# Kernel optimization log

Hardware: AMD Instinct MI355X
Metric: run time of the kernel (lower is better)

Reference implementation:

```python
"""Hybrid bidirectional encoder trunk: DEPTH post-norm (DeepNorm) layers, layer i uses
token mixer (i mod 3): 0 = bidirectional S5 diagonal complex SSM + GLU, 1 = multi-scale
centred pooling mixer, 2 = grouped-query attention with qk-RMSNorm and 2-D axial rotary
positions. Every layer is followed by a squared-ReLU MLP. Two request groups share weights.
Inputs: x_prompt (BATCH, SEQ, D_MODEL), x_sample (DEC_BATCH, DEC_SEQ, D_MODEL).
Outputs: (y_prompt (BATCH, SEQ, D_MODEL), y_sample (DEC_BATCH, DEC_SEQ, D_MODEL)).
"""
import math
import jax, jax.numpy as jnp
from jax import lax


D_MODEL = 2048
BATCH = 2
SEQ = 4096
DEPTH = 4
DEC_BATCH = 8
DEC_SEQ = 4096

N_MIXERS = 3
N_LAYERS_A = len(range(0, DEPTH, N_MIXERS))
N_LAYERS_B = len(range(1, DEPTH, N_MIXERS))
N_LAYERS_C = len(range(2, DEPTH, N_MIXERS))
S5_GROUP_CH = 16
S5_GROUPS = D_MODEL // S5_GROUP_CH
S5_STATE = 64
S5_DT_MIN = 1e-3
S5_DT_MAX = 1e-1
POOL_WINDOWS = (2, 4, 8, 16)
POOL_GROUPS = len(POOL_WINDOWS)
POOL_GROUP_CH = D_MODEL // POOL_GROUPS
HEAD_DIM = 128
N_HEADS = D_MODEL // HEAD_DIM
N_KV_HEADS = 4
GQA_GROUP = N_HEADS // N_KV_HEADS
QKV_DIM = (N_HEADS + 2 * N_KV_HEADS) * HEAD_DIM
Q_BLOCK = 128
GRID_W = 64
ROPE_THETA = 10000.0
ROPE_FREQS = HEAD_DIM // 4
D_FF = 4 * D_MODEL
DEEPNORM_ALPHA = (2 * DEPTH) ** 0.25
DEEPNORM_BETA = (8 * DEPTH) ** -0.25
LN_EPS = 1e-5
RMS_EPS = 1e-6


def _layer_norm(x, g, b):
    xf = x.astype(jnp.float32)
    mu = jnp.mean(xf, axis=-1, keepdims=True)
    xc = xf - mu
    var = jnp.mean(xc * xc, axis=-1, keepdims=True)
    y = xc * lax.rsqrt(var + LN_EPS) * g.astype(jnp.float32) + b.astype(jnp.float32)
    return y.astype(x.dtype)


def _rms_norm(x, g):
    xf = x.astype(jnp.float32)
    y = xf * lax.rsqrt(jnp.mean(xf * xf, axis=-1, keepdims=True) + RMS_EPS) * g.astype(jnp.float32)
    return y.astype(x.dtype)


def _axial_rope_tables(seq_len):
    rows = seq_len // GRID_W
    row = jnp.repeat(jnp.arange(rows, dtype=jnp.float32), GRID_W)
    col = jnp.broadcast_to(jnp.arange(GRID_W, dtype=jnp.float32), (rows, GRID_W)).reshape(-1)
    inv_freq = jnp.power(ROPE_THETA, -jnp.arange(ROPE_FREQS, dtype=jnp.float32) / ROPE_FREQS)
    ang = jnp.stack([row[:, None] * inv_freq, col[:, None] * inv_freq], axis=1)
    return jnp.cos(ang)[:, None], jnp.sin(ang)[:, None]


def _apply_axial_rope(x, cos, sin):
    b, l, h, _ = x.shape
    xr = x.astype(jnp.float32).reshape(b, l, h, 2, 2, ROPE_FREQS)
    x1 = xr[..., 0, :]
    x2 = xr[..., 1, :]
    out = jnp.stack([x1 * cos - x2 * sin, x2 * cos + x1 * sin], axis=-2)
    return out.reshape(x.shape).astype(x.dtype)


def _ssm_combine(left, right):
    a1, b1 = left
    a2, b2 = right
    return a1 * a2, a2 * b1 + b2


def _s5_mixer(x, a_re, a_im, log_step, b_re, b_im, c_re, c_im, d_skip, w_out, w_gate):
    bsz, seq_len, _ = x.shape
    f32 = jnp.float32
    u = x.astype(f32)
    ug = u.reshape(bsz, seq_len, S5_GROUPS, S5_GROUP_CH)
    y = d_skip.astype(f32) * u
    for direction in range(2):
        lam = lax.complex(jnp.minimum(a_re[direction].astype(f32), -1e-4), a_im[direction].astype(f32))
        dt = jnp.exp(log_step[direction].astype(f32))[:, None]
        lam_bar = jnp.exp(lam * dt)
        b = lax.complex(b_re[direction].astype(f32), b_im[direction].astype(f32))
        b_bar = ((lam_bar - 1.0) / lam)[..., None] * b
        bu = lax.complex(jnp.einsum('blgp,gnp->blgn', ug, jnp.real(b_bar)),
                         jnp.einsum('blgp,gnp->blgn', ug, jnp.imag(b_bar)))
        a_seq = jnp.broadcast_to(lam_bar, (1, seq_len) + lam_bar.shape)
        _, h = lax.associative_scan(_ssm_combine, (a_seq, bu), reverse=(direction == 1), axis=1)
        yc = (jnp.einsum('blgn,gpn->blgp', jnp.real(h), c_re[direction].astype(f32))
              - jnp.einsum('blgn,gpn->blgp', jnp.imag(h), c_im[direction].astype(f32)))
        y = y + yc.reshape(bsz, seq_len, D_MODEL)
    g = jax.nn.gelu(y)
    out = (g @ w_out.astype(f32)) * jax.nn.sigmoid(g @ w_gate.astype(f32))
    return out.astype(x.dtype)


def _pool_mixer(x, pool_w, pool_scale):
    bsz, seq_len, _ = x.shape
    xf = x.astype(jnp.float32)
    cs = jnp.concatenate([jnp.zeros((bsz, 1, D_MODEL), jnp.float32), jnp.cumsum(xf, axis=1)], axis=1)
    t = jnp.arange(seq_len)
    pooled = []
    for gi, w in enumerate(POOL_WINDOWS):
        lo = jnp.clip(t - w // 2, 0, seq_len)
        hi = jnp.clip(t + w // 2, 0, seq_len)
        csg = cs[..., gi * POOL_GROUP_CH:(gi + 1) * POOL_GROUP_CH]
        cnt = (hi - lo).astype(jnp.float32)[None, :, None]
        pooled.append((csg[:, hi] - csg[:, lo]) / cnt)
    p = jnp.stack(pooled, axis=2) - xf.reshape(bsz, seq_len, POOL_GROUPS, POOL_GROUP_CH)
    out = jnp.einsum('blgc,gcd->blgd', p, pool_w.astype(jnp.float32)).reshape(bsz, seq_len, D_MODEL)
    out = out * pool_scale.astype(jnp.float32)
    return out.astype(x.dtype)


def _attention_mixer(x, cos, sin, w_qkv, q_norm, k_norm, w_o):
    bsz, seq_len, _ = x.shape
    qkv = x @ w_qkv
    q, k, v = jnp.split(qkv, [N_HEADS * HEAD_DIM, (N_HEADS + N_KV_HEADS) * HEAD_DIM], axis=-1)
    q = q.reshape(bsz, seq_len, N_HEADS, HEAD_DIM)
    k = k.reshape(bsz, seq_len, N_KV_HEADS, HEAD_DIM)
    v = v.reshape(bsz, seq_len, N_KV_HEADS, HEAD_DIM)
    q = _apply_axial_rope(_rms_norm(q, q_norm), cos, sin)
    k = _apply_axial_rope(_rms_norm(k, k_norm), cos, sin)
    n_blk = seq_len // Q_BLOCK
    qb = q.reshape(bsz, n_blk, Q_BLOCK, N_KV_HEADS, GQA_GROUP, HEAD_DIM).transpose(1, 0, 3, 4, 2, 5)
    scale = HEAD_DIM ** -0.5

    def attend(q_blk):
        s = jnp.einsum('bkgqd,bskd->bkgqs', q_blk, k).astype(jnp.float32) * scale
        p = jax.nn.softmax(s, axis=-1).astype(v.dtype)
        return jnp.einsum('bkgqs,bskd->bkgqd', p, v)

    o = lax.map(attend, qb)
    o = o.transpose(1, 0, 4, 2, 3, 5).reshape(bsz, seq_len, D_MODEL)
    return o @ w_o


def _sq_relu_mlp(x, w1, w2):
    h = jax.nn.relu(x @ w1)
    return (h * h) @ w2


def _encoder(x, s5_a_re, s5_a_im, s5_log_step, s5_b_re, s5_b_im, s5_c_re, s5_c_im, s5_d,
             s5_w_out, s5_w_gate, pool_w, pool_scale, attn_w_qkv, attn_q_norm, attn_k_norm,
             attn_w_o, ln1_g, ln1_b, ln2_g, ln2_b, mlp_w1, mlp_w2):
    cos, sin = _axial_rope_tables(x.shape[1])
    for i in range(DEPTH):
        kind = i % N_MIXERS
        j = i // N_MIXERS
        if kind == 0:
            h = _s5_mixer(x, s5_a_re[j], s5_a_im[j], s5_log_step[j], s5_b_re[j], s5_b_im[j],
                          s5_c_re[j], s5_c_im[j], s5_d[j], s5_w_out[j], s5_w_gate[j])
        elif kind == 1:
            h = _pool_mixer(x, pool_w[j], pool_scale[j])
        else:
            h = _attention_mixer(x, cos, sin, attn_w_qkv[j], attn_q_norm[j], attn_k_norm[j], attn_w_o[j])
        x = _layer_norm(DEEPNORM_ALPHA * x + h, ln1_g[i], ln1_b[i])
        x = _layer_norm(DEEPNORM_ALPHA * x + _sq_relu_mlp(x, mlp_w1[i], mlp_w2[i]), ln2_g[i], ln2_b[i])
    return x


def setup_inputs(seed: int = 0) -> dict:
    key = jax.random.key(seed)
    ks = jax.random.split(key, 32)
    f32 = jnp.float32

    def nrm(k, shape, std):
        return std * jax.random.normal(k, shape, f32)

    n_idx = jnp.arange(S5_STATE, dtype=f32)
    a_shape = (N_LAYERS_A, 2, S5_GROUPS, S5_STATE)
    return {
        'x_prompt': nrm(ks[0], (BATCH, SEQ, D_MODEL), 1.0),
        'x_sample': nrm(ks[1], (DEC_BATCH, DEC_SEQ, D_MODEL), 1.0),
        's5_a_re': -0.5 + nrm(ks[2], a_shape, 0.01),
        's5_a_im': math.pi * n_idx + nrm(ks[3], a_shape, 0.01),
        's5_log_step': jax.random.uniform(ks[4], (N_LAYERS_A, 2, S5_GROUPS), f32,
                                          math.log(S5_DT_MIN), math.log(S5_DT_MAX)),
        's5_b_re': nrm(ks[5], (N_LAYERS_A, 2, S5_GROUPS, S5_STATE, S5_GROUP_CH), (2 * S5_GROUP_CH) ** -0.5),
        's5_b_im': nrm(ks[6], (N_LAYERS_A, 2, S5_GROUPS, S5_STATE, S5_GROUP_CH), (2 * S5_GROUP_CH) ** -0.5),
        's5_c_re': nrm(ks[7], (N_LAYERS_A, 2, S5_GROUPS, S5_GROUP_CH, S5_STATE), 0.5 ** 0.5),
        's5_c_im': nrm(ks[8], (N_LAYERS_A, 2, S5_GROUPS, S5_GROUP_CH, S5_STATE), 0.5 ** 0.5),
        's5_d': nrm(ks[9], (N_LAYERS_A, D_MODEL), 1.0),
        's5_w_out': nrm(ks[10], (N_LAYERS_A, D_MODEL, D_MODEL), D_MODEL ** -0.5 * DEEPNORM_BETA),
        's5_w_gate': nrm(ks[11], (N_LAYERS_A, D_MODEL, D_MODEL), D_MODEL ** -0.5),
        'pool_w': nrm(ks[12], (N_LAYERS_B, POOL_GROUPS, POOL_GROUP_CH, POOL_GROUP_CH),
                      POOL_GROUP_CH ** -0.5 * DEEPNORM_BETA),
        'pool_scale': 1.0 + nrm(ks[13], (N_LAYERS_B, D_MODEL), 0.02),
        'attn_w_qkv': nrm(ks[14], (N_LAYERS_C, D_MODEL, QKV_DIM), D_MODEL ** -0.5),
        'attn_q_norm': 1.0 + nrm(ks[15], (N_LAYERS_C, HEAD_DIM), 0.02),
        'attn_k_norm': 1.0 + nrm(ks[16], (N_LAYERS_C, HEAD_DIM), 0.02),
        'attn_w_o': nrm(ks[17], (N_LAYERS_C, D_MODEL, D_MODEL), D_MODEL ** -0.5 * DEEPNORM_BETA),
        'ln1_g': 1.0 + nrm(ks[18], (DEPTH, D_MODEL), 0.02),
        'ln1_b': nrm(ks[19], (DEPTH, D_MODEL), 0.02),
        'ln2_g': 1.0 + nrm(ks[20], (DEPTH, D_MODEL), 0.02),
        'ln2_b': nrm(ks[21], (DEPTH, D_MODEL), 0.02),
        'mlp_w1': nrm(ks[22], (DEPTH, D_MODEL, D_FF), D_MODEL ** -0.5),
        'mlp_w2': nrm(ks[23], (DEPTH, D_FF, D_MODEL), D_FF ** -0.5 * DEEPNORM_BETA),
    }


def reference(x_prompt, x_sample, s5_a_re, s5_a_im, s5_log_step, s5_b_re, s5_b_im, s5_c_re,
              s5_c_im, s5_d, s5_w_out, s5_w_gate, pool_w, pool_scale, attn_w_qkv, attn_q_norm,
              attn_k_norm, attn_w_o, ln1_g, ln1_b, ln2_g, ln2_b, mlp_w1, mlp_w2):
    y_prompt = _encoder(x_prompt, s5_a_re, s5_a_im, s5_log_step, s5_b_re, s5_b_im, s5_c_re,
                        s5_c_im, s5_d, s5_w_out, s5_w_gate, pool_w, pool_scale, attn_w_qkv,
                        attn_q_norm, attn_k_norm, attn_w_o, ln1_g, ln1_b, ln2_g, ln2_b,
                        mlp_w1, mlp_w2)
    y_sample = _encoder(x_sample, s5_a_re, s5_a_im, s5_log_step, s5_b_re, s5_b_im, s5_c_re,
                        s5_c_im, s5_d, s5_w_out, s5_w_gate, pool_w, pool_scale, attn_w_qkv,
                        attn_q_norm, attn_k_norm, attn_w_o, ln1_g, ln1_b, ln2_g, ln2_b,
                        mlp_w1, mlp_w2)
    return (y_prompt, y_sample)
```

## Files before the change

### kernel.hip

```cpp
#include <hip/hip_runtime.h>
#include <hip/hip_cooperative_groups.h>
#include <cstdio>
#include <cstdint>
namespace cg = cooperative_groups;
#ifndef WGM_DOWN
#define WGM_DOWN 4
#endif
#ifndef WGM_UP
#define WGM_UP 8
#endif
#ifndef WGM_OTHER
#define WGM_OTHER 4
#endif
#ifndef LAZY_SCHED
#define LAZY_SCHED 0
#endif
#ifndef EMIT_ON
#define EMIT_ON 0
#endif

#define LAS __attribute__((address_space(3)))
typedef unsigned short bf16_t;
typedef short bf16x8 __attribute__((ext_vector_type(8)));
typedef short s16x4 __attribute__((ext_vector_type(4)));
// ... 239 lines not shown
    PG8_WAIT_V(6); PG8_BAR;
  }
  for (;;) {
    const bool has_next = S.next(ui + 1, nxt);
    const size_t naoff = has_next ? (size_t)nxt.pm * tstepA + (size_t)(nxt.pn >> g.pnShift) * g.pnStrideA : aoffu;
    const char* nA1 = g.A + naoff; const char* nA2 = g.A2 + naoff; const char* nB = has_next ? g.Bt + (size_t)nxt.pn * tstepB : cB;
    for (int t = 0; t < nt; t += 2) {
      const bool last = (t == nt - 2);
      const char* a1 = ktile_ptr(cA1, cA2, t + 1, ksplit, kstepA);
      const char* a2 = last ? ktile_ptr(nA1, nA2, 0, ksplit, kstepA) : ktile_ptr(cA1, cA2, t + 2, ksplit, kstepA);
      const char* a3 = last ? ktile_ptr(nA1, nA2, 1, ksplit, kstepA) : ktile_ptr(cA1, cA2, t + 3, ksplit, kstepA);
      const char* b2 = last ? nB : cB + (size_t)(t + 2) * kstepB; const char* b3 = b2 + kstepB;
      PG8_LDB(B0, 0, 0); PG8_LDB(B1, 0, 1); PG8_SCHED; PG8_LDA(At, 0, 0); PG8_STAGE(PG8_SA(1, 1), a1 + hstepA, voffA);
      PG8_WAIT_V(8); PG8_WAIT_L(0); PG8_BAR; PG8_MMA(0, 0, At, B0); PG8_MMA(0, 1, At, B1); PG8_BAR; PG8_SCHED;
      PG8_LDA(At, 0, 1); PG8_STAGE(PG8_SB(0, 0), b2, voffB); PG8_STAGE(PG8_SB(0, 1), b2 + hstepB, voffB); PG8_STAGE(PG8_SA(0, 0), a2, voffA);
      PG8_WAIT_V(8); PG8_WAIT_L(0); PG8_BAR; PG8_MMA(1, 0, At, B0); PG8_MMA(1, 1, At, B1); PG8_BAR; PG8_SCHED;
      PG8_LDB(B0, 1, 0); PG8_LDB(B1, 1, 1); PG8_SCHED; PG8_LDA(At, 1, 0); PG8_STAGE(PG8_SA(0, 1), a2 + hstepA, voffA);
      PG8_WAIT_V(8); PG8_WAIT_L(0); PG8_BAR; PG8_MMA(0, 0, At, B0); PG8_MMA(0, 1, At, B1); PG8_BAR; PG8_SCHED;
      PG8_LDA(At, 1, 1); PG8_STAGE(PG8_SB(1, 0), b3, voffB); PG8_STAGE(PG8_SB(1, 1), b3 + hstepB, voffB); PG8_STAGE(PG8_SA(1, 0), a3, voffA);
      PG8_WAIT_V(8); PG8_WAIT_L(0); PG8_BAR; PG8_MMA(1, 0, At, B0); PG8_MMA(1, 1, At, B1); PG8_BAR; PG8_SCHED;
    }
    if (wr == 0) PG8_BAR;
    gemm_epilogue(g, acc, cur, wr, wc, fr, fq, lane);
    if (!has_next) break;
#pragma unroll
    for (int a = 0; a < 2; ++a)
#pragma unroll
      for (int b = 0; b < 2; ++b)
#pragma unroll
        for (int m = 0; m < 4; ++m)
#pragma unroll
          for (int n = 0; n < 2; ++n) acc[a][b][m][n] = (f32x4){0.f, 0.f, 0.f, 0.f};
    cur = nxt; cA1 = nA1; cA2 = nA2; cB = nB; aoffu = naoff; ++ui;
    if (wr == 1) PG8_BAR;
  }
  PG8_WAIT_V(0);
  PG8_BAR;
#undef PG8_SA
#undef PG8_SB
#undef PG8_STAGE
#undef PG8_LDA
#undef PG8_LDB
#undef PG8_MMA
#undef PG8_WAIT_V
#undef PG8_WAIT_L
#undef PG8_BAR
#undef PG8_SCHED
}
}

namespace att {
constexpr int D = 128, NW = 8, QBLK = 32, KVBLK = 64;
constexpr float SCALE = 0.088388347648318440f, THR = 8.f;
constexpr int LDQ = QKVD, LDK = 128, LDO = DM;
constexpr size_t SHM_V = KVBLK * D * 2, SHM_K = KVBLK * D * 2, SHM_ATTN = 2 * SHM_V + 2 * SHM_K + NW * 64 * 4;
#define KSWZ(row, colB) ((row) * 256 + ((colB) ^ (((row) & 7) << 4)))
#define SBAR() __builtin_amdgcn_sched_barrier(0)
__device__ __forceinline__ int crow(int r, int hi) { return (r & 3) + 8 * (r >> 2) + 4 * hi; }
__device__ __forceinline__ bf16x8 ld8(const bf16_t* p) { return *reinterpret_cast<const bf16x8*>(p); }
__device__ __forceinline__ void partialSM(f32x16& p0, f32x16& p1, float& m_reg, float& mn, float& alpha) {
  constexpr float C = SCALE * 1.4426950408889634f;
  float pmax = p0[0];
#pragma unroll
  for (int r = 1; r < 16; ++r) pmax = fmaxf(pmax, p0[r]);
#pragma unroll
  for (int r = 0; r < 16; ++r) pmax = fmaxf(pmax, p1[r]);
  { auto rr = __builtin_amdgcn_permlane32_swap(__float_as_uint(pmax), __float_as_uint(pmax), false, false);
    pmax = fmaxf(__uint_as_float(rr[0]), __uint_as_float(rr[1])); }
  if (__builtin_expect(__all(pmax - m_reg <= THR / SCALE), 1)) { mn = m_reg; alpha = 1.f; }
  else { mn = fmaxf(m_reg, pmax); alpha = __builtin_amdgcn_exp2f((m_reg - mn) * C); m_reg = mn; }
  float mnC = -mn * C;
#pragma unroll
  for (int r = 0; r < 16; ++r) p0[r] = fmaf(p0[r], C, mnC);
#pragma unroll
  for (int r = 0; r < 16; ++r) p1[r] = fmaf(p1[r], C, mnC);
#pragma unroll
  for (int r = 0; r < 16; ++r) p0[r] = __builtin_amdgcn_exp2f(p0[r]);
}
__device__ __forceinline__ void finishSM(f32x16& p0, f32x16& p1, float alpha, float& l_reg, bf16x8& pa0, bf16x8& pa1, bf16x8& pa2, bf16x8& pa3) {
#pragma unroll
  for (int r = 0; r < 16; ++r) p1[r] = __builtin_amdgcn_exp2f(p1[r]);
  float ps = 0;
#pragma unroll
  for (int r = 0; r < 16; ++r) ps += p0[r];
#pragma unroll
  for (int r = 0; r < 16; ++r) ps += p1[r];
  { auto rr = __builtin_amdgcn_permlane32_swap(__float_as_uint(ps), __float_as_uint(ps), false, false);
    ps = __uint_as_float(rr[0]) + __uint_as_float(rr[1]); }
  l_reg = l_reg * alpha + ps;
#define PK4(P, BASE, OUT) do { unsigned a0 = cvt_pk_bf16(P[BASE + 0], P[BASE + 1]), a1 = cvt_pk_bf16(P[BASE + 2], P[BASE + 3]);   \
    unsigned b0 = cvt_pk_bf16(P[BASE + 4], P[BASE + 5]), b1 = cvt_pk_bf16(P[BASE + 6], P[BASE + 7]);                              \
    auto r0 = __builtin_amdgcn_permlane32_swap(a0, b0, false, false); auto r1 = __builtin_amdgcn_permlane32_swap(a1, b1, false, false); \
    u32x4 w = {r0[0], r1[0], r0[1], r1[1]}; OUT = *reinterpret_cast<bf16x8*>(&w); } while (0)
  PK4(p0, 0, pa0); PK4(p0, 8, pa1); PK4(p1, 0, pa2); PK4(p1, 8, pa3);
#undef PK4
}
__device__ __forceinline__ void qkt(f32x16& p0, f32x16& p1, const bf16_t* Ks, const bf16x8* qr, int r32, int hi) {
  p0 = f32x16{}; p1 = f32x16{};
#pragma unroll
  for (int d0 = 0; d0 < 8; ++d0) { int cb = (d0 * 16 + hi * 8) * 2;
    bf16x8 b0 = *reinterpret_cast<const bf16x8*>((const char*)Ks + KSWZ(r32, cb));
    bf16x8 b1 = *reinterpret_cast<const bf16x8*>((const char*)Ks + KSWZ(32 + r32, cb));
    p0 = __builtin_amdgcn_mfma_f32_32x32x16_bf16(b0, qr[d0], p0, 0, 0, 0);
    p1 = __builtin_amdgcn_mfma_f32_32x32x16_bf16(b1, qr[d0], p1, 0, 0, 0); }
}
__device__ __forceinline__ int v_st(int k, int c) { const int kk = (k & ~0xC) | ((k & 4) << 1) | ((k & 8) >> 1); return ((kk >> 3) * 4 + (c >> 5)) * 512 + ((kk & 7) * 32 + (c & 31)) * 2; }
__device__ __forceinline__ int v_rd_base(int lane) { return ((lane & 3) << 3) | (((lane >> 2) & 3) << 6) | (((lane >> 4) & 1) << 5) | (((lane >> 5) & 1) << 8); }
// ... 163 lines not shown
#pragma unroll
    for (int k = 0; k < 8; ++k) PWs[tid + 512 * k] = pw[k]; }
  __syncthreads();
  { const int dir = tid >> 8, d = (tid >> 4) & 15, pp = tid & 15; float acc[16];
#pragma unroll
    for (int q = 0; q < 16; ++q) acc[q] = 0.f;
    for (int n = 0; n < 64; ++n) { const f32x2 c = Cc[(dir * 16 + pp) * 64 + n], w = PWs[(dir * 64 + n) * 32 + d];
      const float Wr = c.x * w.x - c.y * w.y, Wi = c.x * w.y + c.y * w.x;
#pragma unroll
      for (int q = 0; q < 16; ++q) { const f32x2 b = Bb[(dir * 64 + n) * 16 + q]; acc[q] += Wr * b.x - Wi * b.y; } }
#pragma unroll
    for (int q = 0; q < 16; ++q) Kt[((dir * 16 + d) * 16 + pp) * 16 + q] = acc[q]; }
  __syncthreads();
  bf16_t* Mout = (bf16_t*)(p.ws + WS_MIX + 32 * MiB); bf16_t* Mst = (bf16_t*)(p.ws + WS_MIX + 16 * MiB);
  for (int it = 0; it < 16; ++it) { const int id = it * 512 + tid, row_l = id >> 6, cgp = id & 63, t = 8 * hf + (row_l >> 4), pp = row_l & 15; float v[8];
    if (cgp < 32) { const int tp = cgp >> 1, q0 = (cgp & 1) * 8;
#pragma unroll
      for (int e = 0; e < 8; ++e) { const int q = q0 + e; float x = 0.f;
        if (tp <= t) x += Kt[((0 * 16 + (t - tp)) * 16 + pp) * 16 + q];
        if (tp >= t) x += Kt[((1 * 16 + (tp - t)) * 16 + pp) * 16 + q];
        if (tp == t && pp == q) x += p.s5_d[j * DM + g * 16 + pp];
        v[e] = x; }
    } else { const int kk0 = (cgp - 32) * 8, dir = kk0 >> 7, n0 = (kk0 & 127) >> 1, slot = 15 + (dir == 0 ? t + 1 : 16 - t);
#pragma unroll
      for (int e = 0; e < 8; ++e) { const int n = n0 + (e >> 1), ri = e & 1; const f32x2 c = Cc[(dir * 16 + pp) * 64 + n], w = PWs[(dir * 64 + n) * 32 + slot];
        v[e] = ri == 0 ? (c.x * w.x - c.y * w.y) : -(c.x * w.y + c.y * w.x); } }
    u32x4 w4; w4.x = cvt_pk_bf16(v[0], v[1]); w4.y = cvt_pk_bf16(v[2], v[3]); w4.z = cvt_pk_bf16(v[4], v[5]); w4.w = cvt_pk_bf16(v[6], v[7]);
    *(u32x4*)(Mout + ((size_t)(g * 256 + t * 16 + pp)) * 512 + cgp * 8) = w4; }
  for (int it = 0; it < 8; ++it) { const int id = it * 512 + tid, row_l = id >> 5, cgp = id & 31, dir = hf, ri = row_l & 1, n = row_l >> 1, tp = cgp >> 1, q0 = (cgp & 1) * 8;
    const f32x2 w = PWs[(dir * 64 + n) * 32 + (dir == 0 ? 15 - tp : tp)]; float v[8];
#pragma unroll
    for (int e = 0; e < 8; ++e) { const f32x2 b = Bb[(dir * 64 + n) * 16 + q0 + e]; v[e] = ri == 0 ? (w.x * b.x - w.y * b.y) : (w.x * b.y + w.y * b.x); }
    u32x4 w4; w4.x = cvt_pk_bf16(v[0], v[1]); w4.y = cvt_pk_bf16(v[2], v[3]); w4.z = cvt_pk_bf16(v[4], v[5]); w4.w = cvt_pk_bf16(v[6], v[7]);
    *(u32x4*)(Mst + ((size_t)(g * 256 + dir * 128 + row_l)) * 256 + cgp * 8) = w4; }
  __syncthreads();
}

__device__ __forceinline__ void phase_prep(const Ctx& cx, const Params& p, int layer, float* L) {
  const int kind = layer % 3, j = layer / 3;
  if (kind == 0) { for (int it = cx.bid; it < 256; it += cx.G) s5_prep_item(cx, L, p, j, it >> 1, it & 1); }
  cvt_job(cx, L, p.w1 + (size_t)layer * DM * DFF, (bf16_t*)(p.ws + WS_W1T), DM, DFF, DM, 0, LAZY_SCHED ? p.ln1g + layer * DM : nullptr, p.ln1b + layer * DM, (float*)(p.ws + WS_CG), (float*)(p.ws + WS_CG) + DFF);
  cvt_job(cx, L, p.w2 + (size_t)layer * DFF * DM, (bf16_t*)(p.ws + WS_W2T), DFF, DM, DFF, 0);
  if (kind == 0) {
    cvt_job(cx, L, p.s5_wout + (size_t)j * DM * DM, (bf16_t*)(p.ws + WS_MIX), DM, DM, DM, 1);
    cvt_job(cx, L, p.s5_wgate + (size_t)j * DM * DM, (bf16_t*)(p.ws + WS_MIX), DM, DM, DM, 2);
  } else if (kind == 1) {
    for (int gi = 0; gi < 4; ++gi) cvt_job(cx, L, p.pool_w + (size_t)gi * 512 * 512, (bf16_t*)(p.ws + WS_MIX) + (size_t)gi * 512 * 512, 512, 512, 512, 0);
  } else {
    cvt_job(cx, L, p.wqkv, (bf16_t*)(p.ws + WS_MIX), DM, QKVD, DM, 0);
    cvt_job(cx, L, p.wo, (bf16_t*)(p.ws + WS_MIX + 12 * MiB), DM, DM, DM, 0);
  }
}

__device__ __forceinline__ void phase_scan(const Ctx& cx, const Params& p, int j) {
  const int lane = cx.tid_() & 63, wave = cx.tid_() >> 6;
  const bf16_t* S = (const bf16_t*)(p.ws + WS_R); bf16_t* H = (bf16_t*)(p.ws + WS_R + 320 * MiB);
  for (int item = wave * cx.G + cx.bid; item < NBATCH * 128; item += 8 * cx.G) {
    const int g = item & 127, b = item >> 7;
    const f32x2 lamF = ((const f32x2*)(p.ws + WS_PW))[(((size_t)(j * 2 + 0) * 128 + g) * 64 + lane) * 32 + 31];
    const f32x2 lamB = ((const f32x2*)(p.ws + WS_PW))[(((size_t)(j * 2 + 1) * 128 + g) * 64 + lane) * 32 + 31];
    f32x2 hF = {0.f, 0.f}, hB = {0.f, 0.f};
    const unsigned* Sb = (const unsigned*)(S + (size_t)b * 256 * 32768 + g * 256 + 2 * lane);
    unsigned* Hb = (unsigned*)(H + (size_t)b * 256 * 32768 + g * 256 + 2 * lane);
    unsigned sF[8], sB[8];
#pragma unroll
    for (int e = 0; e < 8; ++e) { sF[e] = Sb[(size_t)e * 16384]; sB[e] = Sb[(size_t)(255 - e) * 16384 + 64]; }
    for (int c0 = 0; c0 < 256; c0 += 8) {
      unsigned nF[8], nB[8]; const int c1 = (c0 + 8 < 256) ? c0 + 8 : c0;
#pragma unroll
      for (int e = 0; e < 8; ++e) { nF[e] = Sb[(size_t)(c1 + e) * 16384]; nB[e] = Sb[(size_t)(255 - c1 - e) * 16384 + 64]; }
#pragma unroll
      for (int e = 0; e < 8; ++e) { const int cF = c0 + e, cB = 255 - c0 - e;
        Hb[(size_t)cF * 16384] = cvt_pk_bf16(hF.x, hF.y); Hb[(size_t)cB * 16384 + 64] = cvt_pk_bf16(hB.x, hB.y);
        const float sfx = __uint_as_float(sF[e] << 16), sfy = __uint_as_float(sF[e] & 0xffff0000u), sbx = __uint_as_float(sB[e] << 16), sby = __uint_as_float(sB[e] & 0xffff0000u);
        const float fr_ = lamF.x * hF.x - lamF.y * hF.y + sfx, fi_ = lamF.x * hF.y + lamF.y * hF.x + sfy; hF.x = fr_; hF.y = fi_;
        const float br_ = lamB.x * hB.x - lamB.y * hB.y + sbx, bi_ = lamB.x * hB.y + lamB.y * hB.x + sby; hB.x = br_; hB.y = bi_; }
#pragma unroll
      for (int e = 0; e < 8; ++e) { sF[e] = nF[e]; sB[e] = nB[e]; }
    }
  }
}

#ifndef LN_REPS
#define LN_REPS 1
#endif
__device__ __forceinline__ void phase_ln(const Ctx& cx, const Params& p, const float* gam, const float* bet, bool final_, bool s5lay, bool dummy_in) {
 for (int rep = 0; rep < LN_REPS; ++rep) { const bool dummy = dummy_in || rep > 0; if (rep > 0) final_ = false;
  const int lane = cx.tid_() & 63, gw = cx.bid * 8 + (cx.tid_() >> 6), nw = cx.G * 8;
  if (!dummy) for (int i = cx.bid * 512 + cx.tid_(); i < 2 * DFF; i += cx.G * 512) ((float*)(p.ws + WS_CG))[i] = 0.f;
  f32x2* ST = (f32x2*)(p.ws + (dummy ? WS_R + 480 * MiB : WS_ST));
  int row = gw; f32x4 v[8], g4[8], b4[8];
#pragma unroll
  for (int k = 0; k < 8; ++k) { g4[k] = ((const f32x4*)gam)[k * 64 + lane]; b4[k] = ((const f32x4*)bet)[k * 64 + lane]; }
  { const f32x4* xr = (const f32x4*)(p.X + (size_t)min(row, MTOK - 1) * DM);
#pragma unroll
    for (int k = 0; k < 8; ++k) v[k] = xr[k * 64 + lane]; }
  while (row < MTOK) {
    const int nrow = row + nw; f32x4 nv[8];
    { const f32x4* xn = (const f32x4*)(p.X + (size_t)min(nrow, MTOK - 1) * DM);
#pragma unroll
      for (int k = 0; k < 8; ++k) nv[k] = xn[k * 64 + lane]; }
    u32x2* xb0 = (u32x2*)(p.ws + (dummy ? WS_R + 320 * MiB : WS_XB)); u32x2* xb = xb0 + (size_t)row * (DM / 4);
    f32x4* xo = dummy ? (f32x4*)(p.ws + WS_R) + (size_t)row * (DM / 4) : (f32x4*)(p.X + (size_t)row * DM);
    float s = 0.f, q = 0.f;
#pragma unroll
    for (int k = 0; k < 8; ++k) { s += (v[k][0] + v[k][1]) + (v[k][2] + v[k][3]); q += (v[k][0] * v[k][0] + v[k][1] * v[k][1]) + (v[k][2] * v[k][2] + v[k][3] * v[k][3]); }
#pragma unroll
    for (int o = 32; o >= 1; o >>= 1) { const float s2 = __int_as_float(__builtin_amdgcn_ds_bpermute((lane ^ o) << 2, __float_as_int(s))), q2 = __int_as_float(__builtin_amdgcn_ds_bpermute((lane ^ o) << 2, __float_as_int(q))); s += s2; q += q2; }
    const float mean = s * (1.0f / DM); const float rstd = rsqrtf(fmaxf(q * (1.0f / DM) - mean * mean, 0.f) + LN_EPS);
    if (lane == 0) { ST[row] = (f32x2){mean, rstd}; if (!dummy) { float z0; asm volatile("v_mov_b32 %0, 0" : "=v"(z0)); ((f32x2*)(p.ws + WS_ACC))[row] = (f32x2){z0, z0}; } }
#pragma unroll
    for (int k = 0; k < 8; ++k) {
      const f32x4 o = ((v[k] - mean) * rstd) * g4[k] + b4[k];
      if (final_) xo[k * 64 + lane] = o;
      else { u32x2 w; w.x = cvt_pk_bf16(o[0], o[1]); w.y = cvt_pk_bf16(o[2], o[3]);
        if (s5lay) { const unsigned ch = (unsigned)(k * 64 + lane) * 4u; xb0[((size_t)(row >> 4) * 32768 + (ch >> 4) * 256 + (row & 15) * 16 + (ch & 15)) >> 2] = w; }
        else xb[k * 64 + lane] = w; } }
#pragma unroll
    for (int k = 0; k < 8; ++k) v[k] = nv[k];
    row = nrow;
  }
 }
}

__device__ __forceinline__ f32x4 ldbf4(const u32x2* p) { const u32x2 u = *p; return (f32x4){__uint_as_float(u.x << 16), __uint_as_float(u.x & 0xffff0000u), __uint_as_float(u.y << 16), __uint_as_float(u.y & 0xffff0000u)}; }
__device__ __forceinline__ void phase_poolpre(const Ctx& cx, const Params& p) {
  const int tid = cx.tid_(); const int gi = tid >> 7, w2 = 1 << gi;
  u32x2* P = (u32x2*)(p.ws + WS_R);
  for (int it = cx.bid; it < NBATCH * 128; it += cx.G) {
    const int b = it >> 7, t0 = (it & 127) * 32;
    const u32x2* xb = (const u32x2*)(p.ws + WS_XB) + (size_t)b * SEQ * (DM / 4) + tid;
    f32x4 s = {0.f, 0.f, 0.f, 0.f};
    for (int k = -w2; k < w2; ++k) { const int tt = t0 + k; const float m = (tt >= 0 && tt < SEQ) ? 1.f : 0.f; const int tc = min(max(tt, 0), SEQ - 1); s += ldbf4(xb + (size_t)tc * (DM / 4)) * m; }
    for (int i0 = 0; i0 < 32; i0 += 8) {
      f32x4 c[8], ad[8], sb[8];
#pragma unroll
      for (int e = 0; e < 8; ++e) { const int t = t0 + i0 + e; c[e] = ldbf4(xb + (size_t)t * (DM / 4));
        const int ta = t + w2, ts = t - w2; const float ma = ta < SEQ ? 1.f : 0.f, ms = ts >= 0 ? 1.f : 0.f;
        ad[e] = ldbf4(xb + (size_t)min(ta, SEQ - 1) * (DM / 4)) * ma; sb[e] = ldbf4(xb + (size_t)max(ts, 0) * (DM / 4)) * ms; }
#pragma unroll
      for (int e = 0; e < 8; ++e) { const int t = t0 + i0 + e; const int lo = max(t - w2, 0), hi = min(t + w2, SEQ); const float inv = 1.0f / (float)(hi - lo);
        const f32x4 o = s * inv - c[e]; u32x2 w; w.x = cvt_pk_bf16(o[0], o[1]); w.y = cvt_pk_bf16(o[2], o[3]); P[((size_t)b * SEQ + t) * (DM / 4) + tid] = w;
        s += ad[e] - sb[e]; }
    }
  }
}

__device__ __forceinline__ void phase_rope(const Ctx& cx, const Params& p, bool dummy) {
  const int lane = cx.tid_() & 63, gw = cx.bid * 8 + (cx.tid_() >> 6), nw = cx.G * 8;
  const int hsel = lane >> 5, li = lane & 31, s = li >> 4, fp = li & 15, e0 = s * 64 + 2 * fp, e1 = e0 + 32;
  const f32x2 qa = *(const f32x2*)(p.qnorm + e0), qb = *(const f32x2*)(p.qnorm + e1), ka = *(const f32x2*)(p.knorm + e0), kb = *(const f32x2*)(p.knorm + e1);
  const f32x4* RT = (const f32x4*)(p.ws + WS_ROPE);
  bf16_t* QKV = (bf16_t*)(p.ws + WS_R); bf16_t* Kc = (bf16_t*)(p.ws + WS_R + 400 * MiB); bf16_t* Vc = (bf16_t*)(p.ws + WS_R + 440 * MiB);
  for (int tok = gw; tok < MTOK; tok += nw) {
    const int t = tok & (SEQ - 1); const int pos = s == 0 ? (t >> 6) : (t & 63); const f32x4 cs = RT[pos * 16 + fp];
    bf16_t* row = QKV + (size_t)tok * QKVD;
    unsigned ua[10], ub[10];
    const u32x4 vv = *(const u32x4*)(row + 2560 + (lane >> 4) * 128 + (lane & 15) * 8);
#pragma unroll
    for (int i = 0; i < 10; ++i) { const int hd = 2 * i + hsel; ua[i] = *(const unsigned*)(row + hd * 128 + e0); ub[i] = *(const unsigned*)(row + hd * 128 + e1); }
#pragma unroll
    for (int i = 0; i < 10; ++i) {
      const int hd = 2 * i + hsel; bf16_t* orow_ = (i < 8) ? row + hd * 128 : Kc + ((size_t)((tok >> 12) * 4 + (hd - 16)) * SEQ + t) * 128;
      unsigned* p0 = (unsigned*)(orow_ + e0); unsigned* p1 = (unsigned*)(orow_ + e1);
      const unsigned u0 = ua[i], u1 = ub[i];
      const float x1a = __uint_as_float(u0 << 16), x1b = __uint_as_float(u0 & 0xffff0000u), x2a = __uint_as_float(u1 << 16), x2b = __uint_as_float(u1 & 0xffff0000u);
      float ss = (x1a * x1a + x1b * x1b) + (x2a * x2a + x2b * x2b);
#pragma unroll
      for (int o = 16; o >= 1; o >>= 1) ss += __int_as_float(__builtin_amdgcn_ds_bpermute((lane ^ o) << 2, __float_as_int(ss)));
      const float r = rsqrtf(ss * (1.0f / 128.0f) + RMS_EPS); const bool isq = hd < 16;
      const float y1a = x1a * r * (isq ? qa.x : ka.x), y1b = x1b * r * (isq ? qa.y : ka.y), y2a = x2a * r * (isq ? qb.x : kb.x), y2b = x2b * r * (isq ? qb.y : kb.y);
      const float o1a = y1a * cs[0] - y2a * cs[1], o2a = y2a * cs[0] + y1a * cs[1], o1b = y1b * cs[2] - y2b * cs[3], o2b = y2b * cs[2] + y1b * cs[3];
      if (!dummy || o1a == 1.2345e30f) { *p0 = cvt_pk_bf16(o1a, o1b); *p1 = cvt_pk_bf16(o2a, o2b); }
    }
    *(u32x4*)(Vc + ((size_t)((tok >> 12) * 4 + (lane >> 4)) * SEQ + t) * 128 + (lane & 15) * 8) = vv;
  }
}

__device__ __forceinline__ void phase_attn(const Ctx& cx, const Params& p, char* lds) {
  const bf16_t* QKV = (const bf16_t*)(p.ws + WS_R); bf16_t* O = (bf16_t*)(p.ws + WS_R + 240 * MiB);
  const int G = cx.G, c = cx.bid;
  for (int r = 0;; ++r) {
    int pair, unit;
    if (G == 256) { if (r >= 10) break; const int xcd = c & 7, idx = c >> 3; pair = xcd * 5 + (r >> 1); unit = (r & 1) * 32 + idx; }
    else { const int L = r * G + c; if (L >= 2560) break; pair = L >> 6; unit = L & 63; }
    const int b = pair >> 2, kvh = pair & 3, hq = kvh * 4 + (unit >> 4), qb = unit & 15;
    const bf16_t* Qp = QKV + ((size_t)b * SEQ + qb * 256) * QKVD + hq * 128;
    const bf16_t* Kp = (const bf16_t*)(p.ws + WS_R + 400 * MiB) + (size_t)pair * SEQ * 128;
    const bf16_t* Vp = (const bf16_t*)(p.ws + WS_R + 440 * MiB) + (size_t)pair * SEQ * 128;
    bf16_t* Op = O + ((size_t)b * SEQ + qb * 256) * DM + hq * 128;
    att::attn_dense_body(Qp, Kp, Vp, Op, SEQ, lds, cx);
    __syncthreads();
  }
}


#define XB_TMO      128
#define XB_XCNT(j)  (256  + 64 * (j))
#define XB_XSUB(j)  (1280 + 64 * (j))
#define XB_XGEN(j)  (2304 + 64 * (j))
#define XB_TOP      3328
#define XB_TOPGEN   3392
#define XCD_BAR_WORDS 3456
#define XB_SPIN_CAP (1u << 22)
__device__ __forceinline__ unsigned xb_ld(unsigned* p)              { return __hip_atomic_load(p, __ATOMIC_RELAXED, __HIP_MEMORY_SCOPE_AGENT); }
__device__ __forceinline__ unsigned xb_add(unsigned* p, unsigned v) { return __hip_atomic_fetch_add(p, v, __ATOMIC_RELAXED, __HIP_MEMORY_SCOPE_AGENT); }
__device__ __forceinline__ unsigned xb_xcc_id() { return (unsigned)__builtin_amdgcn_s_getreg((3 << 11) | 20) & 0xFu; }
#define XB_SPIN(cond, bar) do { unsigned _sp = 0; while (cond) { __builtin_amdgcn_s_sleep(1); \
    if ((++_sp & 255u) == 0u) { if (xb_ld(&(bar)[XB_TMO])) break; if (_sp > XB_SPIN_CAP) { atomicAdd(&(bar)[XB_TMO], 1u); break; } } } } while (0)
__device__ __forceinline__ void xcd_barrier_complete(unsigned* bar, unsigned x, unsigned G, unsigned& nloc, unsigned& nx) {
  unsigned sum, cnt, mine, sp = 0u;
  for (;;) {
    sum = 0u; cnt = 0u; mine = 0u;
#pragma unroll
    for (unsigned j = 0; j < 16; ++j) { const unsigned c = xb_ld(&bar[XB_XCNT(j)]); sum += c; cnt += (c > 0u) ? 1u : 0u; mine = (j == x) ? c : mine; }
    if (sum == G) break;
    __builtin_amdgcn_s_sleep(1);
    if ((++sp & 255u) == 0u) { if (xb_ld(&bar[XB_TMO])) break; if (sp > XB_SPIN_CAP) { atomicAdd(&bar[XB_TMO], 1u); break; } }
  }
  nloc = mine > 0u ? mine : 1u; nx = cnt > 0u ? cnt : 1u;
}
__device__ __forceinline__ void xcd_barrier(const Ctx& cx, unsigned* bar, volatile LAS unsigned* st) {
  asm volatile("s_waitcnt vmcnt(0)" ::: "memory");
  __syncthreads();
  if (cx.tid_() == 0) {
    const unsigned x = xb_xcc_id();
    __builtin_amdgcn_s_waitcnt(0);
    unsigned nloc = st[0], nx = st[1];
    if (nloc == 0u) { xcd_barrier_complete(bar, x, (unsigned)cx.G, nloc, nx); st[0] = nloc; st[1] = nx; }
    const unsigned old = xb_add(&bar[XB_XSUB(x)], 1u);
    const unsigned gen = old / nloc;
    if (old + 1u == (gen + 1u) * nloc) {
      __builtin_amdgcn_fence(__ATOMIC_RELEASE, "agent");
      asm volatile("s_waitcnt vmcnt(0)" ::: "memory");
      const unsigned og = xb_add(&bar[XB_TOP], 1u);
      const unsigned tg = og / nx;
      if (og + 1u == (tg + 1u) * nx) xb_add(&bar[XB_TOPGEN], 1u);
      else XB_SPIN(xb_ld(&bar[XB_TOPGEN]) == tg, bar);
      __builtin_amdgcn_fence(__ATOMIC_ACQUIRE, "agent");
      xb_add(&bar[XB_XGEN(x)], 1u);
      asm volatile("s_waitcnt vmcnt(0)" ::: "memory");
    } else {
      XB_SPIN(xb_ld(&bar[XB_XGEN(x)]) == gen, bar);
      __builtin_amdgcn_fence(__ATOMIC_ACQUIRE, "agent");
      asm volatile("s_waitcnt vmcnt(0)" ::: "memory");
    }
  }
  __syncthreads();
}

enum { T_PRE = 0, T_PREP, T_S5G1, T_SCAN, T_S5G2, T_GLU, T_LN1, T_UP, T_DOWN, T_LN2, T_POOLPRE, T_POOLG, T_QKV, T_ROPE, T_ATT, T_WO };

constexpr int NSTEPS = LAZY_SCHED ? 31 : 32;
#ifndef PROBE_MASK
#define PROBE_MASK 0
#endif


__device__ __forceinline__ void run_step(const Ctx& cx, const Params& p, int type, int layer, unsigned char* lds, bool dummy) {
  using namespace pg8;
  unsigned char* ws = p.ws;
  const int j = layer / 3;
  bool is_gemm = false; pg8::GemmDesc g;
  g.A = nullptr; g.A2 = nullptr; g.Bt = nullptr; g.rowStrideA = DM * 2; g.ldbBytes = DM * 2; g.pnStrideA = 0; g.pnShift = 0; g.chunked = 0; g.ksplit = 1 << 20; g.nt = 32; g.nM = MTOK / 256; g.nN = 8;
  g.mode = 0; g.out = nullptr; g.ldc = DM; g.lnsel = 0; g.flags = 0; g.layer = layer; g.wgm = WGM_OTHER;
  switch (type) {
    case T_PRE: phase_pre(cx, p); break;
    case T_PREP: phase_prep(cx, p, layer, (float*)lds); break;
    case T_S5G1: is_gemm = true; g.A = (const char*)(ws + WS_XB); g.A2 = g.A; g.Bt = (const char*)(ws + WS_MIX + 16 * MiB); g.rowStrideA = 65536; g.ldbBytes = 512; g.pnStrideA = 512;
      g.nt = 4; g.nM = 10; g.nN = 128; g.mode = 0; g.out = ws + WS_R; g.ldc = 32768; break;
    case T_SCAN: phase_scan(cx, p, j); break;
    case T_S5G2: is_gemm = true; g.A = (const char*)(ws + WS_XB); g.A2 = (const char*)(ws + WS_R + 320 * MiB); g.Bt = (const char*)(ws + WS_MIX + 32 * MiB); g.rowStrideA = 65536; g.ldbBytes = 1024; g.pnStrideA = 512;
      g.ksplit = 4; g.nt = 8; g.nM = 10; g.nN = 128; g.mode = 2; g.out = ws + WS_R + 480 * MiB; g.ldc = 32768; break;
    case T_GLU: is_gemm = true; g.A = (const char*)(ws + WS_R + 480 * MiB); g.A2 = g.A; g.Bt = (const char*)(ws + WS_MIX); g.chunked = 1; g.nN = 16; g.mode = 5; g.out = p.X; if (layer > 0) { g.flags = F_LN_STATS | (EMIT_ON ? F_EMIT : 0); g.lnsel = 2; } else g.flags = F_XIN | (EMIT_ON ? F_EMIT : 0); break;
    case T_LN1: phase_ln(cx, p, p.ln1g + layer * DM, p.ln1b + layer * DM, false, false, dummy); break;
    case T_UP: is_gemm = true; g.A = (const char*)(ws + WS_XB); g.A2 = g.A; g.Bt = (const char*)(ws + WS_W1T); g.nN = 32; g.mode = 1; g.out = ws + WS_R; g.ldc = DFF; g.wgm = WGM_UP; g.flags = LAZY_SCHED ? (F_LN_ACC | F_FOLD) : 0; break;
    case T_DOWN: is_gemm = true; g.A = (const char*)(ws + WS_R); g.A2 = g.A; g.Bt = (const char*)(ws + WS_W2T); g.rowStrideA = DFF * 2; g.ldbBytes = DFF * 2; g.nt = 128; g.mode = 3; g.out = p.X; g.wgm = WGM_DOWN; g.flags = LAZY_SCHED ? F_LN_ACC : F_LN_STATS; g.lnsel = 1; break;
    case T_LN2: phase_ln(cx, p, p.ln2g + layer * DM, p.ln2b + layer * DM, layer == 3, layer == 2, dummy);
      if (!LAZY_SCHED && layer < 3) { __syncthreads(); phase_prep(cx, p, layer + 1, (float*)lds); } break;
    case T_POOLPRE: phase_poolpre(cx, p); break;
    case T_POOLG: is_gemm = true; g.A = (const char*)(ws + WS_R); g.A2 = g.A; g.Bt = (const char*)(ws + WS_MIX); g.ldbBytes = 1024; g.pnStrideA = 1024; g.pnShift = 1; g.nt = 8; g.mode = 4; g.out = p.X; g.flags = F_CSCALE | F_LN_STATS | (EMIT_ON ? F_EMIT : 0); g.lnsel = 2; break;
    case T_QKV: is_gemm = true; g.A = (const char*)(ws + WS_XB); g.A2 = g.A; g.Bt = (const char*)(ws + WS_MIX); g.nN = 12; g.mode = 0; g.out = ws + WS_R; g.ldc = QKVD; break;
    case T_ROPE: phase_rope(cx, p, dummy); break;
    case T_ATT: phase_attn(cx, p, (char*)lds); break;
    case T_WO: is_gemm = true; g.A = (const char*)(ws + WS_R + 240 * MiB); g.A2 = g.A; g.Bt = (const char*)(ws + WS_MIX + 12 * MiB); g.mode = 3; g.out = p.X; g.flags = F_LN_STATS | (EMIT_ON ? F_EMIT : 0); g.lnsel = 2; break;
    default: break;
  }
  if (is_gemm) { if (dummy && g.mode >= 3 && g.mode <= 5) g.mode = 7; pg8::gemm_phase(cx, (LAS unsigned char*)lds, g); }
}


__device__ __forceinline__ void step_info(int s, int& type, int& layer) {
  if (s == 0) { type = T_PRE; layer = 0; return; }
  int r;
#if LAZY_SCHED
  if (s < 9) { layer = 0; r = s - 1; } else if (s < 15) { layer = 1; r = s - 9; } else if (s < 23) { layer = 2; r = s - 15; } else { layer = 3; r = s - 23; }
#else
  if (s < 10) { layer = 0; r = s - 1; } else if (s < 16) { layer = 1; r = s - 10 + 1; } else if (s < 24) { layer = 2; r = s - 16 + 1; } else { layer = 3; r = s - 24 + 1; }
#endif
  const int kind = layer % 3;
  if (r == 0) { type = T_PREP; return; }
  const int nmix = kind == 1 ? 2 : 4;
  if (r <= nmix) {
    const int m = r - 1;
    if (kind == 0) type = (m == 0) ? T_S5G1 : (m == 1) ? T_SCAN : (m == 2) ? T_S5G2 : T_GLU;
    else if (kind == 1) type = (m == 0) ? T_POOLPRE : T_POOLG;
    else type = (m == 0) ? T_QKV : (m == 1) ? T_ROPE : (m == 2) ? T_ATT : T_WO;
    return;
  }
  const int q = r - nmix - 1;
#if LAZY_SCHED
  type = (q == 0) ? T_UP : (q == 1) ? T_DOWN : T_LN2;
#else
  type = (q == 0) ? T_LN1 : (q == 1) ? T_UP : (q == 2) ? T_DOWN : T_LN2;
#endif
}
__global__ void __launch_bounds__(512) fwd_megakernel(Params p_unused) {
  extern __shared__ __attribute__((aligned(16))) unsigned char lds[];
  cg::grid_group grid = cg::this_grid();
  const int wave0 = __builtin_amdgcn_readfirstlane((int)threadIdx.x >> 6);
  { volatile LAS unsigned* st0 = (volatile LAS unsigned*)((LAS unsigned char*)lds + 128 * 1024);
    if (threadIdx.x < 4) st0[threadIdx.x] = 0u;
    __syncthreads();
    KargP pq = (KargP)__builtin_amdgcn_kernarg_segment_ptr();
    if (threadIdx.x == 0) (void)xb_add(&((unsigned*)(pq->ws + WS_BAR))[XB_XCNT(xb_xcc_id())], 1u); }
  for (int s = 0; s < NSTEPS; ++s) {
    int type, layer; step_info(s, type, layer);
    KargP pp = (KargP)__builtin_amdgcn_kernarg_segment_ptr();
    asm volatile("" : "+s"(pp));
    Ctx cx; { int b_ = (int)blockIdx.x, g_ = (int)gridDim.x; asm volatile("" : "+s"(b_)); asm volatile("" : "+s"(g_)); cx.wave0 = wave0; cx.bid = b_; cx.G = g_; }
#if defined(__HIP_DEVICE_COMPILE__)
    const Params p = *pp;
#else
    const Params p = p_unused;
#endif
    run_step(cx, p, type, layer, lds, false);
    if (s + 1 < NSTEPS) {
      if (s == 0) grid.sync();
      else { xcd_barrier(cx, (unsigned*)(p.ws + WS_BAR), (volatile LAS unsigned*)((LAS unsigned char*)lds + 128 * 1024)); }
    }
  }
}
extern "C" void kernel_launch(void* const* d_in, const int* in_sizes, int n_in, void* d_out, int out_size, void* d_ws, size_t ws_size,
                              hipStream_t stream) {
  static int grid_blocks = 0;
  if (!grid_blocks) {
    int dev = 0, cus = 0, per_cu = 0;
    (void)hipGetDevice(&dev);
    (void)hipDeviceGetAttribute(&cus, hipDeviceAttributeMultiprocessorCount, dev);
    (void)hipFuncSetAttribute((const void*)fwd_megakernel, hipFuncAttributeMaxDynamicSharedMemorySize, LDS_BYTES);
    (void)hipOccupancyMaxActiveBlocksPerMultiprocessor(&per_cu, (const void*)fwd_megakernel, 512, LDS_BYTES);
    if (per_cu != 1) per_cu = 1;
    grid_blocks = cus * per_cu;
    if (ws_size < WS_END) fprintf(stderr, "kernel_launch: workspace too small: %zu < %zu\n", ws_size, (size_t)WS_END);
  }
  Params p{};
  p.xp = (const float*)d_in[0]; p.xs = (const float*)d_in[1];
  p.a_re = (const float*)d_in[2]; p.a_im = (const float*)d_in[3]; p.log_step = (const float*)d_in[4];
// ... 13 lines not shown
```

Before: 14.69 ms.

## Fuse S5 scan into first S5 GEMM phase and read K/V in place

Folds the S5 bidirectional scan into the S5G1 GEMM step: each block scans the (batch, group) tiles it produced itself, following the same static tile order, which removes one grid-wide barrier step per S5 layer. The rope phase no longer copies K and V into separate contiguous buffers; attention reads K and V directly from the strided QKV buffer. The intent is fewer grid syncs and less memory traffic. The cost is strided K/V loads in attention and a scan that relies on the block-local tile ownership mapping matching the GEMM's output.

```diff
diff --git a/kernel.hip b/kernel.hip
--- a/kernel.hip
+++ b/kernel.hip
@@ -315,7 +315,7 @@
 namespace att {
 constexpr int D = 128, NW = 8, QBLK = 32, KVBLK = 64;
 constexpr float SCALE = 0.088388347648318440f, THR = 8.f;
-constexpr int LDQ = QKVD, LDK = 128, LDO = DM;
+constexpr int LDQ = QKVD, LDK = QKVD, LDO = DM;
 constexpr size_t SHM_V = KVBLK * D * 2, SHM_K = KVBLK * D * 2, SHM_ATTN = 2 * SHM_V + 2 * SHM_K + NW * 64 * 4;
 #define KSWZ(row, colB) ((row) * 256 + ((colB) ^ (((row) & 7) << 4)))
 #define SBAR() __builtin_amdgcn_sched_barrier(0)
@@ -585,11 +585,14 @@
   }
 }
 
-__device__ __forceinline__ void phase_scan(const Ctx& cx, const Params& p, int j) {
+__device__ __forceinline__ void phase_scan(const Ctx& cx, const Params& p, int j, bool own) {
   const int lane = cx.tid_() & 63, wave = cx.tid_() >> 6;
+  pg8::StaticOrder SO; SO.init(10, 128, (int)cx.G, (int)cx.bid, WGM_OTHER);
   const bf16_t* S = (const bf16_t*)(p.ws + WS_R); bf16_t* H = (bf16_t*)(p.ws + WS_R + 320 * MiB);
-  for (int item = wave * cx.G + cx.bid; item < NBATCH * 128; item += 8 * cx.G) {
-    const int g = item & 127, b = item >> 7;
+  for (int it = wave;; it += 8) {
+    int g, b;
+    if (own) { pg8::Unit u; if (!SO.next(it, u)) break; b = u.pm; g = u.pn; }
+    else { const int item = it * cx.G + cx.bid; if (item >= NBATCH * 128) break; g = item & 127; b = item >> 7; }
     const f32x2 lamF = ((const f32x2*)(p.ws + WS_PW))[(((size_t)(j * 2 + 0) * 128 + g) * 64 + lane) * 32 + 31];
     const f32x2 lamB = ((const f32x2*)(p.ws + WS_PW))[(((size_t)(j * 2 + 1) * 128 + g) * 64 + lane) * 32 + 31];
     f32x2 hF = {0.f, 0.f}, hB = {0.f, 0.f};
@@ -684,18 +687,16 @@
   const int hsel = lane >> 5, li = lane & 31, s = li >> 4, fp = li & 15, e0 = s * 64 + 2 * fp, e1 = e0 + 32;
   const f32x2 qa = *(const f32x2*)(p.qnorm + e0), qb = *(const f32x2*)(p.qnorm + e1), ka = *(const f32x2*)(p.knorm + e0), kb = *(const f32x2*)(p.knorm + e1);
   const f32x4* RT = (const f32x4*)(p.ws + WS_ROPE);
-  bf16_t* QKV = (bf16_t*)(p.ws + WS_R); bf16_t* Kc = (bf16_t*)(p.ws + WS_R + 400 * MiB); bf16_t* Vc = (bf16_t*)(p.ws + WS_R + 440 * MiB);
+  bf16_t* QKV = (bf16_t*)(p.ws + WS_R);
   for (int tok = gw; tok < MTOK; tok += nw) {
     const int t = tok & (SEQ - 1); const int pos = s == 0 ? (t >> 6) : (t & 63); const f32x4 cs = RT[pos * 16 + fp];
     bf16_t* row = QKV + (size_t)tok * QKVD;
     unsigned ua[10], ub[10];
-    const u32x4 vv = *(const u32x4*)(row + 2560 + (lane >> 4) * 128 + (lane & 15) * 8);
 #pragma unroll
     for (int i = 0; i < 10; ++i) { const int hd = 2 * i + hsel; ua[i] = *(const unsigned*)(row + hd * 128 + e0); ub[i] = *(const unsigned*)(row + hd * 128 + e1); }
 #pragma unroll
     for (int i = 0; i < 10; ++i) {
-      const int hd = 2 * i + hsel; bf16_t* orow_ = (i < 8) ? row + hd * 128 : Kc + ((size_t)((tok >> 12) * 4 + (hd - 16)) * SEQ + t) * 128;
-      unsigned* p0 = (unsigned*)(orow_ + e0); unsigned* p1 = (unsigned*)(orow_ + e1);
+      const int hd = 2 * i + hsel; unsigned* p0 = (unsigned*)(row + hd * 128 + e0); unsigned* p1 = (unsigned*)(row + hd * 128 + e1);
       const unsigned u0 = ua[i], u1 = ub[i];
       const float x1a = __uint_as_float(u0 << 16), x1b = __uint_as_float(u0 & 0xffff0000u), x2a = __uint_as_float(u1 << 16), x2b = __uint_as_float(u1 & 0xffff0000u);
       float ss = (x1a * x1a + x1b * x1b) + (x2a * x2a + x2b * x2b);
@@ -706,7 +707,6 @@
       const float o1a = y1a * cs[0] - y2a * cs[1], o2a = y2a * cs[0] + y1a * cs[1], o1b = y1b * cs[2] - y2b * cs[3], o2b = y2b * cs[2] + y1b * cs[3];
       if (!dummy || o1a == 1.2345e30f) { *p0 = cvt_pk_bf16(o1a, o1b); *p1 = cvt_pk_bf16(o2a, o2b); }
     }
-    *(u32x4*)(Vc + ((size_t)((tok >> 12) * 4 + (lane >> 4)) * SEQ + t) * 128 + (lane & 15) * 8) = vv;
   }
 }
 
@@ -719,8 +719,8 @@
     else { const int L = r * G + c; if (L >= 2560) break; pair = L >> 6; unit = L & 63; }
     const int b = pair >> 2, kvh = pair & 3, hq = kvh * 4 + (unit >> 4), qb = unit & 15;
     const bf16_t* Qp = QKV + ((size_t)b * SEQ + qb * 256) * QKVD + hq * 128;
-    const bf16_t* Kp = (const bf16_t*)(p.ws + WS_R + 400 * MiB) + (size_t)pair * SEQ * 128;
-    const bf16_t* Vp = (const bf16_t*)(p.ws + WS_R + 440 * MiB) + (size_t)pair * SEQ * 128;
+    const bf16_t* Kp = QKV + (size_t)b * SEQ * QKVD + 2048 + kvh * 128;
+    const bf16_t* Vp = Kp + 512;
     bf16_t* Op = O + ((size_t)b * SEQ + qb * 256) * DM + hq * 128;
     att::attn_dense_body(Qp, Kp, Vp, Op, SEQ, lds, cx);
     __syncthreads();
@@ -784,7 +784,7 @@
 
 enum { T_PRE = 0, T_PREP, T_S5G1, T_SCAN, T_S5G2, T_GLU, T_LN1, T_UP, T_DOWN, T_LN2, T_POOLPRE, T_POOLG, T_QKV, T_ROPE, T_ATT, T_WO };
 
-constexpr int NSTEPS = LAZY_SCHED ? 31 : 32;
+constexpr int NSTEPS = LAZY_SCHED ? 31 : 30;
 #ifndef PROBE_MASK
 #define PROBE_MASK 0
 #endif
@@ -802,7 +802,7 @@
     case T_PREP: phase_prep(cx, p, layer, (float*)lds); break;
     case T_S5G1: is_gemm = true; g.A = (const char*)(ws + WS_XB); g.A2 = g.A; g.Bt = (const char*)(ws + WS_MIX + 16 * MiB); g.rowStrideA = 65536; g.ldbBytes = 512; g.pnStrideA = 512;
       g.nt = 4; g.nM = 10; g.nN = 128; g.mode = 0; g.out = ws + WS_R; g.ldc = 32768; break;
-    case T_SCAN: phase_scan(cx, p, j); break;
+    case T_SCAN: phase_scan(cx, p, j, false); break;
     case T_S5G2: is_gemm = true; g.A = (const char*)(ws + WS_XB); g.A2 = (const char*)(ws + WS_R + 320 * MiB); g.Bt = (const char*)(ws + WS_MIX + 32 * MiB); g.rowStrideA = 65536; g.ldbBytes = 1024; g.pnStrideA = 512;
       g.ksplit = 4; g.nt = 8; g.nM = 10; g.nN = 128; g.mode = 2; g.out = ws + WS_R + 480 * MiB; g.ldc = 32768; break;
     case T_GLU: is_gemm = true; g.A = (const char*)(ws + WS_R + 480 * MiB); g.A2 = g.A; g.Bt = (const char*)(ws + WS_MIX); g.chunked = 1; g.nN = 16; g.mode = 5; g.out = p.X; if (layer > 0) { g.flags = F_LN_STATS | (EMIT_ON ? F_EMIT : 0); g.lnsel = 2; } else g.flags = F_XIN | (EMIT_ON ? F_EMIT : 0); break;
@@ -819,7 +819,8 @@
     case T_WO: is_gemm = true; g.A = (const char*)(ws + WS_R + 240 * MiB); g.A2 = g.A; g.Bt = (const char*)(ws + WS_MIX + 12 * MiB); g.mode = 3; g.out = p.X; g.flags = F_LN_STATS | (EMIT_ON ? F_EMIT : 0); g.lnsel = 2; break;
     default: break;
   }
-  if (is_gemm) { if (dummy && g.mode >= 3 && g.mode <= 5) g.mode = 7; pg8::gemm_phase(cx, (LAS unsigned char*)lds, g); }
+  if (is_gemm) { if (dummy && g.mode >= 3 && g.mode <= 5) g.mode = 7; pg8::gemm_phase(cx, (LAS unsigned char*)lds, g);
+    if (type == T_S5G1) { __builtin_amdgcn_fence(__ATOMIC_ACQUIRE, "agent"); asm volatile("s_waitcnt vmcnt(0)" ::: "memory"); __syncthreads(); phase_scan(cx, p, j, true); } }
 }
 
 
@@ -829,14 +830,14 @@
 #if LAZY_SCHED
   if (s < 9) { layer = 0; r = s - 1; } else if (s < 15) { layer = 1; r = s - 9; } else if (s < 23) { layer = 2; r = s - 15; } else { layer = 3; r = s - 23; }
 #else
-  if (s < 10) { layer = 0; r = s - 1; } else if (s < 16) { layer = 1; r = s - 10 + 1; } else if (s < 24) { layer = 2; r = s - 16 + 1; } else { layer = 3; r = s - 24 + 1; }
+  if (s < 9) { layer = 0; r = s - 1; } else if (s < 15) { layer = 1; r = s - 9 + 1; } else if (s < 23) { layer = 2; r = s - 15 + 1; } else { layer = 3; r = s - 23 + 1; }
 #endif
   const int kind = layer % 3;
   if (r == 0) { type = T_PREP; return; }
-  const int nmix = kind == 1 ? 2 : 4;
+  const int nmix = kind == 1 ? 2 : (kind == 0 ? 3 : 4);
   if (r <= nmix) {
     const int m = r - 1;
-    if (kind == 0) type = (m == 0) ? T_S5G1 : (m == 1) ? T_SCAN : (m == 2) ? T_S5G2 : T_GLU;
+    if (kind == 0) type = (m == 0) ? T_S5G1 : (m == 1) ? T_S5G2 : T_GLU;
     else if (kind == 1) type = (m == 0) ? T_POOLPRE : T_POOLG;
     else type = (m == 0) ? T_QKV : (m == 1) ? T_ROPE : (m == 2) ? T_ATT : T_WO;
     return;
```

Measured after the change: 14.63 ms. No clear change (-0.4%).
